# Performance work log

Measured on AMD Instinct MI355X. Metric: run time of the kernel, lower is better.

The kernel has to match this reference:

```python
"""Hybrid decoder trunk: YOCO-style dual path with multi-scale pooling mixers (A) followed by
dilated sliding-window attention mixers (B) that all read one shared K/V.

Input  x: (BATCH, SEQ, D_MODEL) float32, plus learned parameters.
Output   : (BATCH, SEQ, D_MODEL) after DEPTH layers and a final RMSNorm.

Layers 0..N_A-1 : x += W_out( [ScaleC * GroupLinear(MultiScaleCausalPool(u) - u)] * silu(gate) ),  [u|gate] = W_in(RMSNorm(x))
Shared K/V      : K = RoPE(RMSNorm(x_A) W_k), V = RMSNorm(x_A) W_v, computed once after the last A layer
Layers N_A..    : x += W_out( Merge_g[ DilatedWindowAttn_g(RoPE(q_g), K, V) ] * silu(gate) ), [q_1|q_2|q_3|gate] = W_in(RMSNorm(x))
"""
import math
import jax, jax.numpy as jnp
from jax import lax

D_MODEL = 2048
BATCH = 4
SEQ = 4096
DEPTH = 4

N_A_LAYERS = DEPTH // 2
N_B_LAYERS = DEPTH - N_A_LAYERS
RMS_EPS = 1e-6

E_A = D_MODEL
POOL_WINDOWS = (2, 4, 8, 16)
N_POOL_GROUPS = len(POOL_WINDOWS)
POOL_GROUP_DIM = E_A // N_POOL_GROUPS

HEAD_DIM = 128
HEADS_PER_GROUP = D_MODEL // HEAD_DIM
DILATED_PAIRS = ((128, 1), (512, 4), (2048, 16))
N_DIL_GROUPS = len(DILATED_PAIRS)
E_B = HEADS_PER_GROUP * HEAD_DIM
ROPE_THETA = 10000.0
NEG_INF = -1e30


def rmsnorm(x, g):
    xf = x.astype(jnp.float32)
    inv = lax.rsqrt(jnp.mean(xf * xf, axis=-1, keepdims=True) + RMS_EPS)
    return (xf * inv).astype(x.dtype) * g


def rope_tables(seq):
    inv_freq = 1.0 / (ROPE_THETA ** (jnp.arange(0, HEAD_DIM, 2, dtype=jnp.float32) / HEAD_DIM))
    ang = jnp.arange(seq, dtype=jnp.float32)[:, None] * inv_freq[None, :]
    return jnp.cos(ang), jnp.sin(ang)


def apply_rope(t, cos, sin):
    tf = t.astype(jnp.float32)
    t1, t2 = tf[..., : HEAD_DIM // 2], tf[..., HEAD_DIM // 2:]
    c, s = cos[None, :, None, :], sin[None, :, None, :]
    return jnp.concatenate([t1 * c - t2 * s, t2 * c + t1 * s], axis=-1).astype(t.dtype)


def multiscale_causal_pool(u):
    b, s, _ = u.shape
    u4 = u.reshape(b, s, N_POOL_GROUPS, POOL_GROUP_DIM)
    csum = jnp.cumsum(u4.astype(jnp.float32), axis=1)
    csum = jnp.concatenate([jnp.zeros_like(csum[:, :1]), csum], axis=1)
    win = jnp.asarray(POOL_WINDOWS, dtype=jnp.int32)
    t1 = jnp.arange(1, s + 1, dtype=jnp.int32)[:, None]
    lower = jnp.maximum(t1 - win[None, :], 0)
    c_lo = csum[:, lower, jnp.arange(N_POOL_GROUPS)[None, :], :]
    count = jnp.minimum(t1, win[None, :]).astype(jnp.float32)
    mean = (csum[:, 1:] - c_lo) / count[None, :, :, None]
    return (mean - u4.astype(jnp.float32)).astype(u.dtype)


def dilated_window_attention(q, k, v, window, dilation):
    """Causal dilated sliding window: query t attends to t, t-d, t-2d, ..., t-window.
    q, k, v: (B, S, H, hd). Returns out (B, S, H, hd) and log-denominator lse (B, S, H).
    Keys are gathered by stride: positions t = m*d + r are split into d residue classes,
    inside each class the pattern is a contiguous band of window//d previous positions,
    evaluated as banded blocks (query block n against key blocks n-1 and n)."""
    b, s, h, hd = q.shape
    d = dilation
    nb = window // dilation
    m = s // d
    nblk = -(-m // nb)
    m_pad = nblk * nb

    def residues(t):
        return t.reshape(b, m, d, h, hd).transpose(0, 2, 3, 1, 4)

    qr, kr, vr = residues(q), residues(k), residues(v)
    qb = jnp.pad(qr, ((0, 0), (0, 0), (0, 0), (0, m_pad - m), (0, 0))).reshape(b, d, h, nblk, nb, hd)
    kv_pad = ((0, 0), (0, 0), (0, 0), (nb, m_pad - m), (0, 0))
    kp = jnp.pad(kr, kv_pad).reshape(b, d, h, nblk + 1, nb, hd)
    vp = jnp.pad(vr, kv_pad).reshape(b, d, h, nblk + 1, nb, hd)
    kb = jnp.concatenate([kp[:, :, :, :-1], kp[:, :, :, 1:]], axis=4)
    vb = jnp.concatenate([vp[:, :, :, :-1], vp[:, :, :, 1:]], axis=4)

    scores = jnp.einsum('bdhnqc,bdhnkc->bdhnqk', qb, kb).astype(jnp.float32) * (1.0 / math.sqrt(hd))
    r_idx = jnp.arange(nb)[:, None]
    c_idx = jnp.arange(2 * nb)[None, :]
    band = (c_idx >= r_idx) & (c_idx <= r_idx + nb)
    blk = jnp.arange(nblk)[:, None, None]
    mask = band[None] & (blk * nb + c_idx[None] >= nb)
    scores = jnp.where(mask[None, None, None], scores, NEG_INF)
    lse = jax.nn.logsumexp(scores, axis=-1)
    p = jnp.exp(scores - lse[..., None]).astype(v.dtype)
    out = jnp.einsum('bdhnqk,bdhnkc->bdhnqc', p, vb)

    out = out.reshape(b, d, h, m_pad, hd)[:, :, :, :m]
    lse = lse.reshape(b, d, h, m_pad)[:, :, :, :m]
    out = out.transpose(0, 3, 1, 2, 4).reshape(b, s, h, hd)
    lse = lse.transpose(0, 3, 1, 2).reshape(b, s, h)
    return out, lse


def setup_inputs(seed: int = 0) -> dict:
    key = jax.random.key(seed)
    ks = jax.random.split(key, 13)
    f32 = jnp.float32
    x = jax.random.normal(ks[0], (BATCH, SEQ, D_MODEL), f32)
    norm_a = 1.0 + 0.1 * jax.random.normal(ks[1], (N_A_LAYERS, D_MODEL), f32)
    w_in_a = jax.random.normal(ks[2], (N_A_LAYERS, D_MODEL, 2 * E_A), f32) * D_MODEL ** -0.5
    w_grp_a = jax.random.normal(ks[3], (N_A_LAYERS, N_POOL_GROUPS, POOL_GROUP_DIM, POOL_GROUP_DIM), f32) * POOL_GROUP_DIM ** -0.5
    scale_a = 1.0 + 0.1 * jax.random.normal(ks[4], (N_A_LAYERS, E_A), f32)
    w_out_a = jax.random.normal(ks[5], (N_A_LAYERS, E_A, D_MODEL), f32) * E_A ** -0.5
    norm_kv = 1.0 + 0.1 * jax.random.normal(ks[6], (D_MODEL,), f32)
    w_k = jax.random.normal(ks[7], (D_MODEL, E_B), f32) * D_MODEL ** -0.5
    w_v = jax.random.normal(ks[8], (D_MODEL, E_B), f32) * D_MODEL ** -0.5
    norm_b = 1.0 + 0.1 * jax.random.normal(ks[9], (N_B_LAYERS, D_MODEL), f32)
    w_in_b = jax.random.normal(ks[10], (N_B_LAYERS, D_MODEL, N_DIL_GROUPS * E_B + E_B), f32) * D_MODEL ** -0.5
    w_out_b = jax.random.normal(ks[11], (N_B_LAYERS, E_B, D_MODEL), f32) * E_B ** -0.5
    norm_f = 1.0 + 0.1 * jax.random.normal(ks[12], (D_MODEL,), f32)
    return {"x": x, "norm_a": norm_a, "w_in_a": w_in_a, "w_grp_a": w_grp_a, "scale_a": scale_a,
            "w_out_a": w_out_a, "norm_kv": norm_kv, "w_k": w_k, "w_v": w_v, "norm_b": norm_b,
            "w_in_b": w_in_b, "w_out_b": w_out_b, "norm_f": norm_f}


def reference(x, norm_a, w_in_a, w_grp_a, scale_a, w_out_a, norm_kv, w_k, w_v, norm_b, w_in_b, w_out_b, norm_f):
    b, s, _ = x.shape
    cos, sin = rope_tables(s)
    k_shared = None
    v_shared = None
    for layer in range(DEPTH):
        if layer < N_A_LAYERS:
            i = layer
            hdn = rmsnorm(x, norm_a[i])
            proj = hdn @ w_in_a[i]
            u, gate = proj[..., :E_A], proj[..., E_A:]
            pooled = multiscale_causal_pool(u)
            y = jnp.einsum('bsgc,gcd->bsgd', pooled, w_grp_a[i]).reshape(b, s, E_A) * scale_a[i]
            x = x + (y * jax.nn.silu(gate)) @ w_out_a[i]
            if layer == N_A_LAYERS - 1:
                kv_in = rmsnorm(x, norm_kv)
                k_shared = apply_rope((kv_in @ w_k).reshape(b, s, HEADS_PER_GROUP, HEAD_DIM), cos, sin)
                v_shared = (kv_in @ w_v).reshape(b, s, HEADS_PER_GROUP, HEAD_DIM)
        else:
            i = layer - N_A_LAYERS
            hdn = rmsnorm(x, norm_b[i])
            proj = hdn @ w_in_b[i]
            q_all = proj[..., : N_DIL_GROUPS * E_B].reshape(b, s, N_DIL_GROUPS, HEADS_PER_GROUP, HEAD_DIM)
            gate = proj[..., N_DIL_GROUPS * E_B:]
            outs = []
            lses = []
            for g, (window, dilation) in enumerate(DILATED_PAIRS):
                q = apply_rope(q_all[:, :, g], cos, sin)
                o_g, lse_g = dilated_window_attention(q, k_shared, v_shared, window, dilation)
                outs.append(o_g)
                lses.append(lse_g)
            alpha = jax.nn.softmax(jnp.stack(lses, axis=0), axis=0)
            merged = jnp.sum(alpha[..., None].astype(x.dtype) * jnp.stack(outs, axis=0), axis=0)
            merged = merged.reshape(b, s, E_B)
            x = x + (merged * jax.nn.silu(gate)) @ w_out_b[i]
    return rmsnorm(x, norm_f)
```

## Files before the change

kernel.hip:

```cpp
#include <hip/hip_runtime.h>
#include <hip/hip_cooperative_groups.h>
#include <cstdio>
#include <cstdint>
namespace cg = cooperative_groups;
namespace pg8 {
#define PG8_LAS __attribute__((address_space(3)))
typedef unsigned short bf16_t;
typedef short bf16x8 __attribute__((ext_vector_type(8)));
typedef float f32x4 __attribute__((ext_vector_type(4)));
typedef unsigned u32x4 __attribute__((ext_vector_type(4)));
constexpr int BM = 256, BK = 64, HALF = 128, HTB = HALF * BK * 2  , STAGE_BYTES = 8 * HTB, NXCD = 8, WGM = 8;

__host__ __device__ __forceinline__ int lds_byte(int r, int c) { const int st = (r >> 4) * 2 + (c >> 5), rr = r & 15, cc = c & 31, ob = rr * 64 + cc * 2; return st * 1024 + (ob ^ (((ob >> 9) & 1) << 5)); }
__host__ __device__ __forceinline__ void stage_rc(int b, int& R, int& C) { const int st = b / 1024, sb = b % 1024, swz = sb ^ (((sb >> 9) & 1) << 5); R = (st >> 1) * 16 + swz / 64; C = (st & 1) * 32 + (swz % 64) / 2; }
__host__ __device__ __forceinline__ int perm32(int rho) { const int n = rho >> 4, i = rho & 15; return 8 * (i >> 2) + 4 * n + (i & 3); }

struct Unit { int pm, pn; };
struct Gemm { const bf16_t* A; const bf16_t* Bt; int M, N, K, lda, agrp, ldb, bmode; };

struct StaticOrder {
    int nM, nN, nwg, G, c;
    __host__ __device__ void init(int M, int N, int G_, int c_) { nM = M / BM; nN = N / BM; nwg = nM * nN; G = G_; c = c_; }
    __host__ __device__ bool next(int i, Unit& u) const {
        const long L = (long)i * G + c; if (L >= nwg) return false;
// ... 321 lines not shown
    LAS float* scr = (LAS float*)(lds + wave * 16384);
    const int gw = vcu * 8 + wave, NGW = G * 8;
    const float* norm_a = p.in[1]; const float* w_in_a = p.in[2]; const float* w_grp_a = p.in[3]; const float* w_out_a = p.in[5];
    { const float* x = p.in[0]; bf16_t* xb = (bf16_t*)(ws + WS_BUF0); float* ssq = (float*)(ws + WS_SSQ);
      for (int row = gw; row < T; row += NGW) { const f32x4* xr = (const f32x4*)(x + (size_t)row * D) + lane; float s = 0.f; u32x2* o = (u32x2*)(xb + (size_t)row * D) + lane;
#pragma unroll
          for (int j = 0; j < 8; ++j) { const f32x4 v = __builtin_nontemporal_load(xr + 64 * j); s += (v[0] * v[0] + v[1] * v[1]) + (v[2] * v[2] + v[3] * v[3]); u32x2 w; w.x = cvt_pk_bf16(v[0], v[1]); w.y = cvt_pk_bf16(v[2], v[3]); o[64 * j] = w; }
#pragma unroll
          for (int o2 = 1; o2 < 64; o2 <<= 1) s += __shfl_xor(s, o2);
          if (lane == 0) ssq[row] = s; }
      for (int i = (vcu * 512 + tid); i < 4 * T; i += G * 512) ssq[T + i] = 0.f;
    }
    { float* cosT = (float*)(ws + WS_COS); float* sinT = (float*)(ws + WS_SIN);
      for (int i = (vcu * 512 + tid); i < SEQ * 64; i += G * 512) { const int s = i >> 6, f = i & 63;
          const float inv_freq = (float)exp2(-(double)f * (13.287712379549449 / 64.0));
          const float ang = (float)s * inv_freq; double t = (double)ang * 0.15915494309189535; t -= floor(t); const float tf = (float)t;
          cosT[i] = __builtin_amdgcn_cosf(tf); sinT[i] = __builtin_amdgcn_sinf(tf); } }
    for (int i = 0; i < 2; ++i) {
        convert_job(w_in_a + (size_t)i * D * 2 * D, 2 * D, D, D, D, norm_a + i * D, (bf16_t*)(ow + (i ? WS_WINA1 : WS_WINA0)) + (size_t)D * D, false, gw, NGW, scr, lane);
        { const float* wsrc = w_in_a + (size_t)i * D * 2 * D; const float* gv = norm_a + i * D; bf16_t* wu = (bf16_t*)(ws + WS_WU) + (size_t)i * D * D;
          for (int it = vcu * 512 + tid; it < D * D / 8; it += G * 512) { const int k = it >> 8, c8 = (it & 255) * 8; const float gk = gv[k];
              const f32x4 a = __builtin_nontemporal_load((const f32x4*)(wsrc + (size_t)k * 2 * D + c8)) * gk, b = __builtin_nontemporal_load((const f32x4*)(wsrc + (size_t)k * 2 * D + c8 + 4)) * gk;
              u32x4 w; w.x = cvt_pk_bf16(a[0], a[1]); w.y = cvt_pk_bf16(a[2], a[3]); w.z = cvt_pk_bf16(b[0], b[1]); w.w = cvt_pk_bf16(b[2], b[3]);
              *(u32x4*)(wu + (size_t)k * D + c8) = w; } }
        convert_job(w_out_a + (size_t)i * D * D, D, 0, D, D, nullptr, (bf16_t*)(ow + (i ? WS_WOUTA1 : WS_WOUTA0)), false, gw, NGW, scr, lane);
    }
    {
      for (int it = gw; it < 1024; it += NGW) { const int mi = it >> 7, li = it & 127, kb = li >> 4, nb = li & 15; const int layer = mi >> 2, grp = mi & 3;
          bf16_t* dst = (bf16_t*)(ow + (layer ? WS_WG1 : WS_WG0)) + (size_t)grp * 512 * 512;
          transpose_item(w_grp_a + (size_t)mi * 512 * 512, 512, 32 * nb, nullptr, dst, 512, 32 * nb, scr, 64 * kb, lane); } }
}
__device__ __forceinline__ void convert_bweights(const Params& p, LAS unsigned char* lds, int lv, int LG) {
    const int tid = tid_l(), lane = tid & 63, wave = tid >> 6; unsigned char* ws = p.ws; unsigned char* ow = (unsigned char*)p.out;
    LAS float* scr = (LAS float*)(lds + wave * 16384); const int gw = lv * 8 + wave, NGW = LG * 8;
    const float* norm_kv = p.in[6]; const float* w_k = p.in[7]; const float* w_v = p.in[8]; const float* norm_b = p.in[9]; const float* w_in_b = p.in[10]; const float* w_out_b = p.in[11];
    bf16_t* sa = (bf16_t*)(ws + WS_SLOTA);
    convert_job(w_k, D, 0, D, D, norm_kv, sa, true, gw, NGW, scr, lane);
    convert_job(w_v, D, 0, D, D, norm_kv, sa + (size_t)D * D, false, gw, NGW, scr, lane);
    convert_job(w_in_b, 4 * D, 0, D, 3 * D, norm_b, sa + (size_t)2 * D * D, true, gw, NGW, scr, lane);
    convert_job(w_in_b, 4 * D, 3 * D, D, D, norm_b, sa + (size_t)5 * D * D, false, gw, NGW, scr, lane);
    convert_job(w_out_b, D, 0, D, D, nullptr, (bf16_t*)(ws + WS_WOUTB0), false, gw, NGW, scr, lane);
    bf16_t* sb = (bf16_t*)(ow + OUT_WINB1);
    convert_job(w_in_b + (size_t)D * 4 * D, 4 * D, 0, D, 3 * D, norm_b + D, sb, true, gw, NGW, scr, lane);
    convert_job(w_in_b + (size_t)D * 4 * D, 4 * D, 3 * D, D, D, norm_b + D, sb + (size_t)3 * D * D, false, gw, NGW, scr, lane);
    convert_job(w_out_b + (size_t)D * D, D, 0, D, D, nullptr, (bf16_t*)(ow + OUT_WOUTB1), false, gw, NGW, scr, lane);
}

__device__ __forceinline__ void pool_phase(const bf16_t* __restrict__ z, const bf16_t* __restrict__ sg, const float* __restrict__ scale, bf16_t* __restrict__ h, int lv, int LG, int half) {
    const int nthr = LG * 512;
    for (int it0 = lv * 512 + tid_l(); it0 < 256 * 256; it0 += nthr) { const int item = half * 256 * 256 + it0;
        const int cc = item & 255, seg = item >> 8; const int t0 = seg * 32, s0 = t0 & (SEQ - 1); const int w = 2 << (cc >> 6);
        const bf16_t* up = z + (size_t)t0 * D + cc * 8; const bf16_t* gp = sg + (size_t)t0 * D + cc * 8; bf16_t* pp = h + (size_t)t0 * D + cc * 8;
        const f32x4 sc0 = *(const f32x4*)(scale + cc * 8), sc1 = *(const f32x4*)(scale + cc * 8 + 4);
        const float scv[8] = {sc0[0], sc0[1], sc0[2], sc0[3], sc1[0], sc1[1], sc1[2], sc1[3]};
        float sum[8];
#pragma unroll
        for (int j = 0; j < 8; ++j) sum[j] = 0.f;
        if (s0 > 0) for (int k = 1; k < w; ++k) { const u32x4 v = *(const u32x4*)(up - (size_t)k * D);
            sum[0] += bf_lo(v.x); sum[1] += bf_hi(v.x); sum[2] += bf_lo(v.y); sum[3] += bf_hi(v.y); sum[4] += bf_lo(v.z); sum[5] += bf_hi(v.z); sum[6] += bf_lo(v.w); sum[7] += bf_hi(v.w); }
#pragma unroll 8
        for (int i = 0; i < 32; ++i) { const int s = s0 + i; const u32x4 v = *(const u32x4*)(up + (size_t)i * D), gq = *(const u32x4*)(gp + (size_t)i * D);
            float c[8] = {bf_lo(v.x), bf_hi(v.x), bf_lo(v.y), bf_hi(v.y), bf_lo(v.z), bf_hi(v.z), bf_lo(v.w), bf_hi(v.w)};
            const float gt[8] = {bf_lo(gq.x), bf_hi(gq.x), bf_lo(gq.y), bf_hi(gq.y), bf_lo(gq.z), bf_hi(gq.z), bf_lo(gq.w), bf_hi(gq.w)};
            const float rc = 1.0f / (float)((s + 1 < w) ? (s + 1) : w); float o[8];
#pragma unroll
            for (int j = 0; j < 8; ++j) { sum[j] += c[j]; o[j] = (sum[j] * rc - c[j]) * scv[j] * gt[j]; }
            u32x4 ov; ov.x = cvt_pk_bf16(o[0], o[1]); ov.y = cvt_pk_bf16(o[2], o[3]); ov.z = cvt_pk_bf16(o[4], o[5]); ov.w = cvt_pk_bf16(o[6], o[7]);
            *(u32x4*)(pp + (size_t)i * D) = ov;
            if (s - w + 1 >= 0) { const u32x4 r = *(const u32x4*)(up + (ptrdiff_t)(i - w + 1) * D);
                sum[0] -= bf_lo(r.x); sum[1] -= bf_hi(r.x); sum[2] -= bf_lo(r.y); sum[3] -= bf_hi(r.y); sum[4] -= bf_lo(r.z); sum[5] -= bf_hi(r.z); sum[6] -= bf_lo(r.w); sum[7] -= bf_hi(r.w); } }
    }
}

__device__ __forceinline__ void final_norm(const bf16_t* xb, float* out, const float* ssq, const float* gam, int lv, int LG, int half) {
    const int tidf = tid_l(); const int lane = tidf & 63, wave = tidf >> 6;
    for (int r0 = lv * 8 + wave; r0 < T / 2; r0 += LG * 8) { const int row = half * (T / 2) + r0; const float inv = rsqrtf(ssq[row] * (1.0f / D) + RMS_EPS); const u32x4* xr = (const u32x4*)(xb + (size_t)row * D) + lane; f32x4* orow = (f32x4*)(out + (size_t)row * D) + 2 * lane; const f32x4* gr = (const f32x4*)gam + 2 * lane;
#pragma unroll
        for (int j = 0; j < 4; ++j) { const u32x4 v = xr[64 * j]; const f32x4 g0 = gr[128 * j], g1 = gr[128 * j + 1];
            f32x4 a = (f32x4){bf_lo(v.x), bf_hi(v.x), bf_lo(v.y), bf_hi(v.y)}, b = (f32x4){bf_lo(v.z), bf_hi(v.z), bf_lo(v.w), bf_hi(v.w)};
            __builtin_nontemporal_store(a * inv * g0, orow + 128 * j); __builtin_nontemporal_store(b * inv * g1, orow + 128 * j + 1); } }
}

__device__ __forceinline__ s16x4 tr_read(unsigned addr) { s16x4 r; asm volatile("ds_read_b64_tr_b16 %0, %1" : "=&v"(r) : "v"(addr) : "memory"); return r; }
struct AUnit { int g, b, h, r, n; };
template <int PH> __device__ __forceinline__ AUnit attn_decode(int u, int half) {
    AUnit a; int bh;
    if (PH == 0) { const int k = u >> 7, x = (u >> 5) & 3, j = u & 31; a.g = 1 + (k & 1); bh = 32 * half + 4 * (k >> 1) + x; if (a.g == 1) { a.n = j & 7; a.r = j >> 3; } else { a.n = j & 1; a.r = j >> 1; } }
    else { a.g = 0; a.n = u & 31; a.r = 0; bh = 32 * half + (u >> 5); }
    a.b = bh >> 4; a.h = bh & 15; return a;
}
template <int IS_V> __device__ __forceinline__ void attn_dma(LAS unsigned char* tile, const bf16_t* src, const AUnit& a, int w, int lane) {
    const int dsh = 2 * a.g; const int rsub = lane >> 4, pc = lane & 15;
    const unsigned hbase = (unsigned)(((a.b * NH + a.h) * SEQ + a.r) * 256);
#pragma unroll
    for (int it = 0; it < 8; ++it) { const int row = 32 * w + 4 * it + rsub; int pk = (a.n - 1) * 128 + row; pk = pk < 0 ? 0 : pk;
        const int f = IS_V ? 2 * (row & 7) : (row & 15);
        const unsigned goff = hbase + ((unsigned)(pk * 256) << dsh) + 16u * (unsigned)(pc ^ f);
        __builtin_amdgcn_global_load_lds((const unsigned*)((const char*)src + (size_t)goff), (LAS unsigned*)(tile + (32 * w + 4 * it) * 256), 16, 0, 0); }
}
template <int OFF> __device__ __forceinline__ s16x4 tr_read_o(unsigned addr) { s16x4 r; asm volatile("ds_read_b64_tr_b16 %0, %1 offset:%2" : "=&v"(r) : "v"(addr), "i"(OFF) : "memory"); return r; }
template <int PH>
__device__ __forceinline__ void attn_phase(LAS unsigned char* lds, const bf16_t* Kb, const bf16_t* Vb, bf16_t* Qb, bf16_t* sg, float* lse, int vcu, int G, int half) {
    const int nunits = PH == 0 ? 2048 : 1024;
    int tid_ = threadIdx.x; asm volatile("" : "+v"(tid_));
    const int tid = tid_, w = __builtin_amdgcn_readfirstlane(tid >> 6), lane = tid & 63, ln = lane & 15, q = lane >> 4;
    const int i = 16 * w + ln;
    LAS unsigned char* Kt = lds; LAS unsigned char* Vt = lds + 65536;
    __syncthreads();
    for (int z = tid; z < 256; z += 512) *(LAS u32x4*)(Vt + 65536 + z * 16) = (u32x4){0u, 0u, 0u, 0u};
    const LAS unsigned char* kb4[4]; unsigned vb8[8];
    { const int k7 = (4 * q + (ln >> 2)) & 7;
#pragma unroll
      for (int c = 0; c < 4; ++c) kb4[c] = Kt + (16 * w + ln) * 256 + 16 * ((4 * c + q) ^ ln);
#pragma unroll
      for (int db = 0; db < 8; ++db) vb8[db] = (unsigned)(uintptr_t)Vt + (16 * w + 4 * q + (ln >> 2)) * 256 + 16 * ((ln & 3) >> 1) + 8 * (ln & 1) + 32 * (db ^ k7); }
    int u = vcu;
    if (u < nunits) {
        AUnit a = attn_decode<PH>(u, half);
        bf16x8 qn[4];
        attn_dma<0>(Kt, Kb, a, w, lane);
        { const int sq0 = ((a.n * 128 + i) << (2 * a.g)) + a.r; const bf16_t* qp0 = Qb + ((size_t)((a.g * 4 + a.b) * NH + a.h) * SEQ + sq0) * 128;
#pragma unroll
          for (int c = 0; c < 4; ++c) qn[c] = *(const bf16x8*)(qp0 + 32 * c + 8 * q); }
        for (;;) {
            const int dsh = 2 * a.g, n = a.n, g = a.g, h = a.h;
            const int sq = ((n * 128 + i) << dsh) + a.r; const size_t qrow = (size_t)(a.b * SEQ + sq);
            bf16_t* qp = Qb + ((size_t)((g * 4 + a.b) * NH + h) * SEQ + sq) * 128;
            asm volatile("s_waitcnt vmcnt(0)" ::: "memory");
            __syncthreads();
            attn_dma<1>(Vt, Vb, a, w, lane);
            bf16x8 qf[4];
#pragma unroll
            for (int c = 0; c < 4; ++c) qf[c] = qn[c];
            const int un = u + G; const bool has_next = un < nunits; AUnit an = a;
            if (has_next) an = attn_decode<PH>(un, half);
            f32x4 s[10];
            { bf16x8 kf[2][4];
#define AT_LOADK(buf, jt_) do { _Pragma("unroll") for (int c = 0; c < 4; ++c) kf[buf][c] = *(const LAS bf16x8*)(kb4[c] + 4096 * (jt_)); } while (0)
              AT_LOADK(0, 0);
#pragma unroll
              for (int jt = 0; jt < 9; ++jt) {
                  if (jt + 1 < 9) AT_LOADK((jt + 1) & 1, jt + 1);
                  __builtin_amdgcn_sched_barrier(0);
                  f32x4 acc = (f32x4){0.f, 0.f, 0.f, 0.f};
#pragma unroll
                  for (int c = 0; c < 4; ++c) acc = __builtin_amdgcn_mfma_f32_16x16x32_bf16(kf[jt & 1][c], qf[c], acc, 0, 0, 0);
                  s[jt] = acc;
                  __builtin_amdgcn_sched_barrier(0);
              }
#undef AT_LOADK
            }
            float mx = -1e30f; const int e0 = 4 * q - ln;
#pragma unroll
            for (int jt = 0; jt < 9; ++jt) { const int tl = w + jt; const bool tv = (tl < 16) && (n > 0 || tl >= 8);
#pragma unroll
                for (int j = 0; j < 4; ++j) { bool ok = tv; if (jt == 0) ok = ok && (e0 + j >= 0); if (jt == 8) ok = ok && (e0 + j <= 0);
                    const float v = ok ? s[jt][j] : -1e30f; s[jt][j] = v; mx = fmaxf(mx, v); } }
            mx = fmaxf(mx, __shfl_xor(mx, 16)); mx = fmaxf(mx, __shfl_xor(mx, 32));
            float l = 0.f;
#pragma unroll
            for (int jt = 0; jt < 9; ++jt)
#pragma unroll
                for (int j = 0; j < 4; ++j) { const float pv = __builtin_amdgcn_exp2f(s[jt][j] - mx); s[jt][j] = pv; l += pv; }
            s[9] = (f32x4){0.f, 0.f, 0.f, 0.f};
            l += __shfl_xor(l, 16); l += __shfl_xor(l, 32);
            u32x4 pbu[5];
#pragma unroll
            for (int ch = 0; ch < 5; ++ch) { pbu[ch].x = cvt_pk_bf16(s[2 * ch][0], s[2 * ch][1]); pbu[ch].y = cvt_pk_bf16(s[2 * ch][2], s[2 * ch][3]); pbu[ch].z = cvt_pk_bf16(s[2 * ch + 1][0], s[2 * ch + 1][1]); pbu[ch].w = cvt_pk_bf16(s[2 * ch + 1][2], s[2 * ch + 1][3]); }
            asm volatile("s_waitcnt vmcnt(0)" ::: "memory");
            __syncthreads();
            if (has_next) { attn_dma<0>(Kt, Kb, an, w, lane);
                const int sqn = ((an.n * 128 + i) << (2 * an.g)) + an.r; const bf16_t* qpn = Qb + ((size_t)((an.g * 4 + an.b) * NH + an.h) * SEQ + sqn) * 128;
#pragma unroll
                for (int c = 0; c < 4; ++c) qn[c] = *(const bf16x8*)(qpn + 32 * c + 8 * q); }
            u32x2 a1[8], a2[8], gg[8]; float L1 = 0.f, L2 = 0.f; bf16_t* gp = sg + qrow * D + h * 128;
            if (PH == 1) { const bf16_t* q1 = qp + (size_t)4 * NH * SEQ * 128; const bf16_t* q2 = qp + (size_t)8 * NH * SEQ * 128;
                L1 = lse[qrow * NH + h]; L2 = lse[(size_t)T * NH + qrow * NH + h];
#pragma unroll
                for (int db = 0; db < 8; ++db) { a1[db] = *(const u32x2*)(q1 + 16 * db + 4 * q); a2[db] = *(const u32x2*)(q2 + 16 * db + 4 * q); gg[db] = *(const u32x2*)(gp + 16 * db + 4 * q); } }
            f32x4 o[8];
#pragma unroll
            for (int db = 0; db < 8; ++db) o[db] = (f32x4){0.f, 0.f, 0.f, 0.f};
            { s16x4 lo[2][4], hi[2][4];
#define AT_TRISSUE(buf, st_) do { _Pragma("unroll") for (int d4 = 0; d4 < 4; ++d4) { lo[buf][d4] = tr_read_o<4096 * (2 * ((st_) >> 1))>(vb8[4 * ((st_) & 1) + d4]); hi[buf][d4] = tr_read_o<4096 * (2 * ((st_) >> 1) + 1)>(vb8[4 * ((st_) & 1) + d4]); } } while (0)
#define AT_PVSTEP(st_) do { \
                  if ((st_) + 1 < 10) { AT_TRISSUE(((st_) + 1) & 1, ((st_) + 1 < 10 ? (st_) + 1 : 9)); asm volatile("s_waitcnt lgkmcnt(8)" ::: "memory"); } \
                  else asm volatile("s_waitcnt lgkmcnt(0)" ::: "memory"); \
                  __builtin_amdgcn_sched_barrier(0); \
                  { union { u32x4 uu; bf16x8 v; } pb; pb.uu = pbu[(st_) >> 1]; \
                    _Pragma("unroll") for (int d4 = 0; d4 < 4; ++d4) { const bf16x8 vf = (bf16x8){lo[(st_) & 1][d4][0], lo[(st_) & 1][d4][1], lo[(st_) & 1][d4][2], lo[(st_) & 1][d4][3], hi[(st_) & 1][d4][0], hi[(st_) & 1][d4][1], hi[(st_) & 1][d4][2], hi[(st_) & 1][d4][3]}; \
                      o[4 * ((st_) & 1) + d4] = __builtin_amdgcn_mfma_f32_16x16x32_bf16(vf, pb.v, o[4 * ((st_) & 1) + d4], 0, 0, 0); } } \
                  __builtin_amdgcn_sched_barrier(0); } while (0)
              AT_TRISSUE(0, 0);
              AT_PVSTEP(0); AT_PVSTEP(1); AT_PVSTEP(2); AT_PVSTEP(3); AT_PVSTEP(4); AT_PVSTEP(5); AT_PVSTEP(6); AT_PVSTEP(7); AT_PVSTEP(8); AT_PVSTEP(9);
#undef AT_PVSTEP
#undef AT_TRISSUE
            }
            const float invl = 1.0f / l, L = mx + __builtin_amdgcn_logf(l);
            if (PH == 0) {
#pragma unroll
                for (int db = 0; db < 8; ++db) { u32x2 wv; wv.x = cvt_pk_bf16(o[db][0] * invl, o[db][1] * invl); wv.y = cvt_pk_bf16(o[db][2] * invl, o[db][3] * invl); *(u32x2*)(qp + 16 * db + 4 * q) = wv; }
                if (q == 0) lse[(size_t)(g - 1) * T * NH + qrow * NH + h] = L;
            } else {
                const float Lm = fmaxf(L, fmaxf(L1, L2));
                const float x0 = __builtin_amdgcn_exp2f(L - Lm), x1 = __builtin_amdgcn_exp2f(L1 - Lm), x2 = __builtin_amdgcn_exp2f(L2 - Lm); const float inv = 1.0f / (x0 + x1 + x2);
                const float w0 = x0 * inv * invl, w1 = x1 * inv, w2 = x2 * inv;
#pragma unroll
                for (int db = 0; db < 8; ++db) {
                    const float r0 = (w0 * o[db][0] + w1 * bf_lo(a1[db].x) + w2 * bf_lo(a2[db].x)) * bf_lo(gg[db].x), r1 = (w0 * o[db][1] + w1 * bf_hi(a1[db].x) + w2 * bf_hi(a2[db].x)) * bf_hi(gg[db].x);
                    const float r2 = (w0 * o[db][2] + w1 * bf_lo(a1[db].y) + w2 * bf_lo(a2[db].y)) * bf_lo(gg[db].y), r3 = (w0 * o[db][3] + w1 * bf_hi(a1[db].y) + w2 * bf_hi(a2[db].y)) * bf_hi(gg[db].y);
                    u32x2 wv; wv.x = cvt_pk_bf16(r0, r1); wv.y = cvt_pk_bf16(r2, r3); *(u32x2*)(gp + 16 * db + 4 * q) = wv; }
            }
            if (!has_next) break;
            u = un; a = an;
        }
    }
    __syncthreads();
}

#define XB_TMO      128
#define XB_XCNT(j)  (256  + 64 * (j))
#define XB_XSUB(j)  (1280 + 64 * (j))
#define XB_XGEN(j)  (2304 + 64 * (j))
#define XB_TOP      3328
#define XB_TOPGEN   3392
#define XCD_BAR_WORDS 3456
#define XB_SPIN_CAP (1u << 18)

__device__ __forceinline__ unsigned xb_ld(unsigned* p)              { return __hip_atomic_load(p, __ATOMIC_RELAXED, __HIP_MEMORY_SCOPE_AGENT); }
__device__ __forceinline__ unsigned xb_add(unsigned* p, unsigned v) { return __hip_atomic_fetch_add(p, v, __ATOMIC_RELAXED, __HIP_MEMORY_SCOPE_AGENT); }
__device__ __forceinline__ unsigned xb_xcc_id() { return (unsigned)__builtin_amdgcn_s_getreg((3 << 11) | 20) & 0xFu; }
#define XB_SPIN(cond, bar) do { unsigned _sp = 0; while (cond) { __builtin_amdgcn_s_sleep(1); \
    if ((++_sp & 255u) == 0u) { if (xb_ld(&(bar)[XB_TMO])) break; if (_sp > XB_SPIN_CAP) { atomicAdd(&(bar)[XB_TMO], 1u); break; } } } } while (0)

struct XcdBarrier {
    unsigned gsz;
    unsigned* bar; unsigned x;
    volatile LAS unsigned* st;
};

__device__ __forceinline__ XcdBarrier xcd_barrier_post(unsigned* bar, volatile LAS unsigned* st, unsigned gsz) {
    XcdBarrier b; b.gsz = gsz; b.bar = bar; b.x = xb_xcc_id(); b.st = st;
    if (threadIdx.x == 0) (void)xb_add(&bar[XB_XCNT(b.x)], 1u);
    return b;
}
__device__ __forceinline__ void xcd_barrier_complete(unsigned* bar, unsigned x, unsigned& nloc, unsigned& nx, unsigned G) {
    unsigned sum, cnt, mine, sp = 0u;
    for (;;) {
        sum = 0u; cnt = 0u; mine = 0u;
#pragma unroll
        for (unsigned j = 0; j < 16; ++j) { const unsigned c = xb_ld(&bar[XB_XCNT(j)]); sum += c; cnt += (c > 0u) ? 1u : 0u; mine = (j == x) ? c : mine; }
        if (sum == G) break;
        __builtin_amdgcn_s_sleep(1);
        if ((++sp & 255u) == 0u) { if (xb_ld(&bar[XB_TMO])) break; if (sp > XB_SPIN_CAP) { atomicAdd(&bar[XB_TMO], 1u); break; } }
    }
    nloc = mine > 0u ? mine : 1u; nx = cnt > 0u ? cnt : 1u;
}

__device__ __forceinline__ void xcd_barrier(const XcdBarrier& b) {
    asm volatile("s_waitcnt vmcnt(0)" ::: "memory");
    __syncthreads();
    if (threadIdx.x == 0) {
        unsigned* bar = b.bar;
        __builtin_amdgcn_s_waitcnt(0);
        unsigned nloc = b.st[0], nx = b.st[1];
        if (nloc == 0u) { xcd_barrier_complete(bar, b.x, nloc, nx, b.gsz); b.st[0] = nloc; b.st[1] = nx; }
        const unsigned old = xb_add(&bar[XB_XSUB(b.x)], 1u);
        const unsigned gen = old / nloc;
        if (old + 1u == (gen + 1u) * nloc) {
            __builtin_amdgcn_fence(__ATOMIC_RELEASE, "agent");
            asm volatile("s_waitcnt vmcnt(0)" ::: "memory");
            const unsigned og = xb_add(&bar[XB_TOP], 1u);
            const unsigned tg = og / nx;
            if (og + 1u == (tg + 1u) * nx) xb_add(&bar[XB_TOPGEN], 1u);
            else XB_SPIN(xb_ld(&bar[XB_TOPGEN]) == tg, bar);
            __builtin_amdgcn_fence(__ATOMIC_ACQUIRE, "agent");
            xb_add(&bar[XB_XGEN(b.x)], 1u);
            asm volatile("s_waitcnt vmcnt(0)" ::: "memory");
        } else {
            XB_SPIN(xb_ld(&bar[XB_XGEN(b.x)]) == gen, bar);
            __builtin_amdgcn_fence(__ATOMIC_ACQUIRE, "agent");
            asm volatile("s_waitcnt vmcnt(0)" ::: "memory");
        }
    }
    __syncthreads();
}

__device__ __forceinline__ void flag_set(unsigned* f) { __hip_atomic_store(f, 1u, __ATOMIC_RELEASE, __HIP_MEMORY_SCOPE_AGENT); }
__device__ __forceinline__ void flag_wait(unsigned* f) {
    if (threadIdx.x == 0) { unsigned sp = 0u;
        while (__hip_atomic_load(f, __ATOMIC_RELAXED, __HIP_MEMORY_SCOPE_AGENT) == 0u) { __builtin_amdgcn_s_sleep(4); if (++sp > (1u << 22)) break; }
        __builtin_amdgcn_fence(__ATOMIC_ACQUIRE, "agent"); asm volatile("s_waitcnt vmcnt(0)" ::: "memory"); }
    __syncthreads();
}
// ... 83 lines not shown
```

Measured before the change: 2.745 ms.

## Process two query blocks per attention unit sharing one staged K/V tile

Each attention work unit now covers 256 queries (two 128-query blocks) instead of 128, staging a 384-row K/V window once and having each wave compute two 16-row query tiles against overlapping key tiles. Global-to-LDS async DMA is replaced by register-staged loads that are written to swizzled LDS behind raw barriers, so the next unit's K prefetch overlaps with the PV stage. This halves the K/V traffic per query and the number of units, in exchange for higher register pressure from the doubled score and output accumulators and fewer units to balance across CUs.

```diff
diff --git a/kernel.hip b/kernel.hip
--- a/kernel.hip
+++ b/kernel.hip
@@ -427,134 +427,146 @@
 }
 
 __device__ __forceinline__ s16x4 tr_read(unsigned addr) { s16x4 r; asm volatile("ds_read_b64_tr_b16 %0, %1" : "=&v"(r) : "v"(addr) : "memory"); return r; }
-struct AUnit { int g, b, h, r, n; };
+struct AUnit { int g, b, h, r, np; };
 template <int PH> __device__ __forceinline__ AUnit attn_decode(int u, int half) {
     AUnit a; int bh;
-    if (PH == 0) { const int k = u >> 7, x = (u >> 5) & 3, j = u & 31; a.g = 1 + (k & 1); bh = 32 * half + 4 * (k >> 1) + x; if (a.g == 1) { a.n = j & 7; a.r = j >> 3; } else { a.n = j & 1; a.r = j >> 1; } }
-    else { a.g = 0; a.n = u & 31; a.r = 0; bh = 32 * half + (u >> 5); }
+    if (PH == 0) { const int k = u >> 7, x = (u >> 5) & 3, j = u & 31; bh = 32 * half + 4 * k + x; if (j < 16) { a.g = 1; a.r = j >> 2; a.np = j & 3; } else { a.g = 2; a.r = j - 16; a.np = 0; } }
+    else { a.g = 0; a.np = u & 15; a.r = 0; bh = 32 * half + (u >> 4); }
     a.b = bh >> 4; a.h = bh & 15; return a;
 }
-template <int IS_V> __device__ __forceinline__ void attn_dma(LAS unsigned char* tile, const bf16_t* src, const AUnit& a, int w, int lane) {
-    const int dsh = 2 * a.g; const int rsub = lane >> 4, pc = lane & 15;
-    const unsigned hbase = (unsigned)(((a.b * NH + a.h) * SEQ + a.r) * 256);
-#pragma unroll
-    for (int it = 0; it < 8; ++it) { const int row = 32 * w + 4 * it + rsub; int pk = (a.n - 1) * 128 + row; pk = pk < 0 ? 0 : pk;
-        const int f = IS_V ? 2 * (row & 7) : (row & 15);
-        const unsigned goff = hbase + ((unsigned)(pk * 256) << dsh) + 16u * (unsigned)(pc ^ f);
-        __builtin_amdgcn_global_load_lds((const unsigned*)((const char*)src + (size_t)goff), (LAS unsigned*)(tile + (32 * w + 4 * it) * 256), 16, 0, 0); }
+__device__ __forceinline__ void attn_issue(u32x4 (&st)[12], const bf16_t* src, const AUnit& a, int tid) {
+    const int dsh = 2 * a.g; const int c0 = tid >> 4, ch = tid & 15;
+    const unsigned rstep = (unsigned)(32 * 256) << dsh;
+    const unsigned voff0 = (unsigned)((((a.b * NH + a.h) * SEQ + a.r) * 128 + ch * 8) * 2) + (unsigned)((((2 * a.np - 1) * 128 + c0) * 256) << dsh);
+#pragma unroll
+    for (int it = 0; it < 12; ++it) { st[it] = (u32x4){0u, 0u, 0u, 0u};
+        if (a.np > 0 || it >= 4) st[it] = *(const u32x4*)((const char*)src + (size_t)(voff0 + (unsigned)it * rstep)); }
 }
 template <int OFF> __device__ __forceinline__ s16x4 tr_read_o(unsigned addr) { s16x4 r; asm volatile("ds_read_b64_tr_b16 %0, %1 offset:%2" : "=&v"(r) : "v"(addr), "i"(OFF) : "memory"); return r; }
+#define AT_RAWBAR() do { asm volatile("s_waitcnt lgkmcnt(0)" ::: "memory"); __builtin_amdgcn_s_barrier(); asm volatile("" ::: "memory"); } while (0)
 template <int PH>
 __device__ __forceinline__ void attn_phase(LAS unsigned char* lds, const bf16_t* Kb, const bf16_t* Vb, bf16_t* Qb, bf16_t* sg, float* lse, int vcu, int G, int half) {
-    const int nunits = PH == 0 ? 2048 : 1024;
+    const int nunits = PH == 0 ? 1024 : 512;
     int tid_ = threadIdx.x; asm volatile("" : "+v"(tid_));
     const int tid = tid_, w = __builtin_amdgcn_readfirstlane(tid >> 6), lane = tid & 63, ln = lane & 15, q = lane >> 4;
-    const int i = 16 * w + ln;
-    LAS unsigned char* Kt = lds; LAS unsigned char* Vt = lds + 65536;
-    __syncthreads();
-    for (int z = tid; z < 256; z += 512) *(LAS u32x4*)(Vt + 65536 + z * 16) = (u32x4){0u, 0u, 0u, 0u};
+    const int hh = w >> 2, jq = w & 3, T0 = 8 * hh + 2 * jq;
+    const int e0 = 4 * q - ln;
     const LAS unsigned char* kb4[4]; unsigned vb8[8];
     { const int k7 = (4 * q + (ln >> 2)) & 7;
 #pragma unroll
-      for (int c = 0; c < 4; ++c) kb4[c] = Kt + (16 * w + ln) * 256 + 16 * ((4 * c + q) ^ ln);
-#pragma unroll
-      for (int db = 0; db < 8; ++db) vb8[db] = (unsigned)(uintptr_t)Vt + (16 * w + 4 * q + (ln >> 2)) * 256 + 16 * ((ln & 3) >> 1) + 8 * (ln & 1) + 32 * (db ^ k7); }
+      for (int c = 0; c < 4; ++c) kb4[c] = lds + (16 * T0 + ln) * 256 + 16 * ((4 * c + q) ^ ln);
+#pragma unroll
+      for (int db = 0; db < 8; ++db) vb8[db] = (unsigned)(uintptr_t)lds + (16 * T0 + 4 * q + (ln >> 2)) * 256 + 16 * ((ln & 3) >> 1) + 8 * (ln & 1) + 32 * (db ^ k7); }
+    LAS unsigned char* kst = lds + (tid >> 4) * 256 + 16 * ((tid & 15) ^ ((tid >> 4) & 15));
+    LAS unsigned char* vst = lds + (tid >> 4) * 256 + 16 * ((tid & 15) ^ (2 * ((tid >> 4) & 7)));
+    __syncthreads();
     int u = vcu;
     if (u < nunits) {
         AUnit a = attn_decode<PH>(u, half);
-        bf16x8 qn[4];
-        attn_dma<0>(Kt, Kb, a, w, lane);
-        { const int sq0 = ((a.n * 128 + i) << (2 * a.g)) + a.r; const bf16_t* qp0 = Qb + ((size_t)((a.g * 4 + a.b) * NH + a.h) * SEQ + sq0) * 128;
-#pragma unroll
-          for (int c = 0; c < 4; ++c) qn[c] = *(const bf16x8*)(qp0 + 32 * c + 8 * q); }
+        u32x4 st[12];
+        attn_issue(st, Kb, a, tid);
         for (;;) {
-            const int dsh = 2 * a.g, n = a.n, g = a.g, h = a.h;
-            const int sq = ((n * 128 + i) << dsh) + a.r; const size_t qrow = (size_t)(a.b * SEQ + sq);
-            bf16_t* qp = Qb + ((size_t)((g * 4 + a.b) * NH + h) * SEQ + sq) * 128;
-            asm volatile("s_waitcnt vmcnt(0)" ::: "memory");
-            __syncthreads();
-            attn_dma<1>(Vt, Vb, a, w, lane);
-            bf16x8 qf[4];
-#pragma unroll
-            for (int c = 0; c < 4; ++c) qf[c] = qn[c];
+            const int dsh = 2 * a.g, np = a.np, g = a.g, h = a.h;
+            bf16x8 qf[2][4];
+#pragma unroll
+            for (int s2 = 0; s2 < 2; ++s2) { const int sq0 = ((((2 * np + hh) * 128 + 32 * jq + 16 * s2 + ln)) << dsh) + a.r; const bf16_t* qp0 = Qb + ((size_t)((g * 4 + a.b) * NH + h) * SEQ + sq0) * 128;
+#pragma unroll
+                for (int c = 0; c < 4; ++c) qf[s2][c] = *(const bf16x8*)(qp0 + 32 * c + 8 * q); }
+#pragma unroll
+            for (int it = 0; it < 12; ++it) *(LAS u32x4*)(kst + it * 8192) = st[it];
+            AT_RAWBAR();
+            attn_issue(st, Vb, a, tid);
             const int un = u + G; const bool has_next = un < nunits; AUnit an = a;
             if (has_next) an = attn_decode<PH>(un, half);
-            f32x4 s[10];
+            f32x4 s0[10], s1[10];
             { bf16x8 kf[2][4];
 #define AT_LOADK(buf, jt_) do { _Pragma("unroll") for (int c = 0; c < 4; ++c) kf[buf][c] = *(const LAS bf16x8*)(kb4[c] + 4096 * (jt_)); } while (0)
               AT_LOADK(0, 0);
 #pragma unroll
-              for (int jt = 0; jt < 9; ++jt) {
-                  if (jt + 1 < 9) AT_LOADK((jt + 1) & 1, jt + 1);
+              for (int jt = 0; jt < 10; ++jt) {
+                  if (jt + 1 < 10) AT_LOADK((jt + 1) & 1, jt + 1);
                   __builtin_amdgcn_sched_barrier(0);
-                  f32x4 acc = (f32x4){0.f, 0.f, 0.f, 0.f};
-#pragma unroll
-                  for (int c = 0; c < 4; ++c) acc = __builtin_amdgcn_mfma_f32_16x16x32_bf16(kf[jt & 1][c], qf[c], acc, 0, 0, 0);
-                  s[jt] = acc;
+                  if (jt < 9) { f32x4 acc = (f32x4){0.f, 0.f, 0.f, 0.f};
+#pragma unroll
+                      for (int c = 0; c < 4; ++c) acc = __builtin_amdgcn_mfma_f32_16x16x32_bf16(kf[jt & 1][c], qf[0][c], acc, 0, 0, 0);
+                      s0[jt] = acc; }
+                  if (jt > 0) { f32x4 acc = (f32x4){0.f, 0.f, 0.f, 0.f};
+#pragma unroll
+                      for (int c = 0; c < 4; ++c) acc = __builtin_amdgcn_mfma_f32_16x16x32_bf16(kf[jt & 1][c], qf[1][c], acc, 0, 0, 0);
+                      s1[jt] = acc; }
                   __builtin_amdgcn_sched_barrier(0);
               }
 #undef AT_LOADK
             }
-            float mx = -1e30f; const int e0 = 4 * q - ln;
-#pragma unroll
-            for (int jt = 0; jt < 9; ++jt) { const int tl = w + jt; const bool tv = (tl < 16) && (n > 0 || tl >= 8);
-#pragma unroll
-                for (int j = 0; j < 4; ++j) { bool ok = tv; if (jt == 0) ok = ok && (e0 + j >= 0); if (jt == 8) ok = ok && (e0 + j <= 0);
-                    const float v = ok ? s[jt][j] : -1e30f; s[jt][j] = v; mx = fmaxf(mx, v); } }
-            mx = fmaxf(mx, __shfl_xor(mx, 16)); mx = fmaxf(mx, __shfl_xor(mx, 32));
-            float l = 0.f;
-#pragma unroll
-            for (int jt = 0; jt < 9; ++jt)
-#pragma unroll
-                for (int j = 0; j < 4; ++j) { const float pv = __builtin_amdgcn_exp2f(s[jt][j] - mx); s[jt][j] = pv; l += pv; }
-            s[9] = (f32x4){0.f, 0.f, 0.f, 0.f};
-            l += __shfl_xor(l, 16); l += __shfl_xor(l, 32);
-            u32x4 pbu[5];
-#pragma unroll
-            for (int ch = 0; ch < 5; ++ch) { pbu[ch].x = cvt_pk_bf16(s[2 * ch][0], s[2 * ch][1]); pbu[ch].y = cvt_pk_bf16(s[2 * ch][2], s[2 * ch][3]); pbu[ch].z = cvt_pk_bf16(s[2 * ch + 1][0], s[2 * ch + 1][1]); pbu[ch].w = cvt_pk_bf16(s[2 * ch + 1][2], s[2 * ch + 1][3]); }
-            asm volatile("s_waitcnt vmcnt(0)" ::: "memory");
-            __syncthreads();
-            if (has_next) { attn_dma<0>(Kt, Kb, an, w, lane);
-                const int sqn = ((an.n * 128 + i) << (2 * an.g)) + an.r; const bf16_t* qpn = Qb + ((size_t)((an.g * 4 + an.b) * NH + an.h) * SEQ + sqn) * 128;
-#pragma unroll
-                for (int c = 0; c < 4; ++c) qn[c] = *(const bf16x8*)(qpn + 32 * c + 8 * q); }
-            u32x2 a1[8], a2[8], gg[8]; float L1 = 0.f, L2 = 0.f; bf16_t* gp = sg + qrow * D + h * 128;
-            if (PH == 1) { const bf16_t* q1 = qp + (size_t)4 * NH * SEQ * 128; const bf16_t* q2 = qp + (size_t)8 * NH * SEQ * 128;
-                L1 = lse[qrow * NH + h]; L2 = lse[(size_t)T * NH + qrow * NH + h];
-#pragma unroll
-                for (int db = 0; db < 8; ++db) { a1[db] = *(const u32x2*)(q1 + 16 * db + 4 * q); a2[db] = *(const u32x2*)(q2 + 16 * db + 4 * q); gg[db] = *(const u32x2*)(gp + 16 * db + 4 * q); } }
-            f32x4 o[8];
-#pragma unroll
-            for (int db = 0; db < 8; ++db) o[db] = (f32x4){0.f, 0.f, 0.f, 0.f};
+            s0[9] = (f32x4){0.f, 0.f, 0.f, 0.f}; s1[0] = (f32x4){0.f, 0.f, 0.f, 0.f};
+            float mx0 = -1e30f, mx1 = -1e30f;
+#pragma unroll
+            for (int jt = 0; jt < 10; ++jt) { const bool tv = (np > 0) || (T0 + jt >= 8);
+#pragma unroll
+                for (int j = 0; j < 4; ++j) {
+                    if (jt < 9) { bool ok = tv; if (jt == 0) ok = ok && (e0 + j >= 0); if (jt == 8) ok = ok && (e0 + j <= 0); const float v = ok ? s0[jt][j] : -1e30f; s0[jt][j] = v; mx0 = fmaxf(mx0, v); }
+                    if (jt > 0) { bool ok = tv; if (jt == 1) ok = ok && (e0 + j >= 0); if (jt == 9) ok = ok && (e0 + j <= 0); const float v = ok ? s1[jt][j] : -1e30f; s1[jt][j] = v; mx1 = fmaxf(mx1, v); } } }
+            mx0 = fmaxf(mx0, __shfl_xor(mx0, 16)); mx0 = fmaxf(mx0, __shfl_xor(mx0, 32)); mx1 = fmaxf(mx1, __shfl_xor(mx1, 16)); mx1 = fmaxf(mx1, __shfl_xor(mx1, 32));
+            float l0 = 0.f, l1 = 0.f;
+#pragma unroll
+            for (int jt = 0; jt < 10; ++jt)
+#pragma unroll
+                for (int j = 0; j < 4; ++j) { if (jt < 9) { const float pv = __builtin_amdgcn_exp2f(s0[jt][j] - mx0); s0[jt][j] = pv; l0 += pv; } if (jt > 0) { const float pv = __builtin_amdgcn_exp2f(s1[jt][j] - mx1); s1[jt][j] = pv; l1 += pv; } }
+            l0 += __shfl_xor(l0, 16); l0 += __shfl_xor(l0, 32); l1 += __shfl_xor(l1, 16); l1 += __shfl_xor(l1, 32);
+            u32x4 pb0[5], pb1[5];
+#pragma unroll
+            for (int ch = 0; ch < 5; ++ch) { pb0[ch].x = cvt_pk_bf16(s0[2 * ch][0], s0[2 * ch][1]); pb0[ch].y = cvt_pk_bf16(s0[2 * ch][2], s0[2 * ch][3]); pb0[ch].z = cvt_pk_bf16(s0[2 * ch + 1][0], s0[2 * ch + 1][1]); pb0[ch].w = cvt_pk_bf16(s0[2 * ch + 1][2], s0[2 * ch + 1][3]);
+                pb1[ch].x = cvt_pk_bf16(s1[2 * ch][0], s1[2 * ch][1]); pb1[ch].y = cvt_pk_bf16(s1[2 * ch][2], s1[2 * ch][3]); pb1[ch].z = cvt_pk_bf16(s1[2 * ch + 1][0], s1[2 * ch + 1][1]); pb1[ch].w = cvt_pk_bf16(s1[2 * ch + 1][2], s1[2 * ch + 1][3]); }
+            AT_RAWBAR();
+#pragma unroll
+            for (int it = 0; it < 12; ++it) *(LAS u32x4*)(vst + it * 8192) = st[it];
+            AT_RAWBAR();
+            if (has_next) attn_issue(st, Kb, an, tid);
+            f32x4 o0[8], o1[8];
+#pragma unroll
+            for (int db = 0; db < 8; ++db) { o0[db] = (f32x4){0.f, 0.f, 0.f, 0.f}; o1[db] = (f32x4){0.f, 0.f, 0.f, 0.f}; }
             { s16x4 lo[2][4], hi[2][4];
 #define AT_TRISSUE(buf, st_) do { _Pragma("unroll") for (int d4 = 0; d4 < 4; ++d4) { lo[buf][d4] = tr_read_o<4096 * (2 * ((st_) >> 1))>(vb8[4 * ((st_) & 1) + d4]); hi[buf][d4] = tr_read_o<4096 * (2 * ((st_) >> 1) + 1)>(vb8[4 * ((st_) & 1) + d4]); } } while (0)
 #define AT_PVSTEP(st_) do { \
                   if ((st_) + 1 < 10) { AT_TRISSUE(((st_) + 1) & 1, ((st_) + 1 < 10 ? (st_) + 1 : 9)); asm volatile("s_waitcnt lgkmcnt(8)" ::: "memory"); } \
                   else asm volatile("s_waitcnt lgkmcnt(0)" ::: "memory"); \
                   __builtin_amdgcn_sched_barrier(0); \
-                  { union { u32x4 uu; bf16x8 v; } pb; pb.uu = pbu[(st_) >> 1]; \
+                  { union { u32x4 uu; bf16x8 v; } pa, pc; pa.uu = pb0[(st_) >> 1]; pc.uu = pb1[(st_) >> 1]; \
                     _Pragma("unroll") for (int d4 = 0; d4 < 4; ++d4) { const bf16x8 vf = (bf16x8){lo[(st_) & 1][d4][0], lo[(st_) & 1][d4][1], lo[(st_) & 1][d4][2], lo[(st_) & 1][d4][3], hi[(st_) & 1][d4][0], hi[(st_) & 1][d4][1], hi[(st_) & 1][d4][2], hi[(st_) & 1][d4][3]}; \
-                      o[4 * ((st_) & 1) + d4] = __builtin_amdgcn_mfma_f32_16x16x32_bf16(vf, pb.v, o[4 * ((st_) & 1) + d4], 0, 0, 0); } } \
+                      o0[4 * ((st_) & 1) + d4] = __builtin_amdgcn_mfma_f32_16x16x32_bf16(vf, pa.v, o0[4 * ((st_) & 1) + d4], 0, 0, 0); \
+                      o1[4 * ((st_) & 1) + d4] = __builtin_amdgcn_mfma_f32_16x16x32_bf16(vf, pc.v, o1[4 * ((st_) & 1) + d4], 0, 0, 0); } } \
                   __builtin_amdgcn_sched_barrier(0); } while (0)
               AT_TRISSUE(0, 0);
               AT_PVSTEP(0); AT_PVSTEP(1); AT_PVSTEP(2); AT_PVSTEP(3); AT_PVSTEP(4); AT_PVSTEP(5); AT_PVSTEP(6); AT_PVSTEP(7); AT_PVSTEP(8); AT_PVSTEP(9);
 #undef AT_PVSTEP
 #undef AT_TRISSUE
             }
-            const float invl = 1.0f / l, L = mx + __builtin_amdgcn_logf(l);
-            if (PH == 0) {
-#pragma unroll
-                for (int db = 0; db < 8; ++db) { u32x2 wv; wv.x = cvt_pk_bf16(o[db][0] * invl, o[db][1] * invl); wv.y = cvt_pk_bf16(o[db][2] * invl, o[db][3] * invl); *(u32x2*)(qp + 16 * db + 4 * q) = wv; }
-                if (q == 0) lse[(size_t)(g - 1) * T * NH + qrow * NH + h] = L;
-            } else {
-                const float Lm = fmaxf(L, fmaxf(L1, L2));
-                const float x0 = __builtin_amdgcn_exp2f(L - Lm), x1 = __builtin_amdgcn_exp2f(L1 - Lm), x2 = __builtin_amdgcn_exp2f(L2 - Lm); const float inv = 1.0f / (x0 + x1 + x2);
-                const float w0 = x0 * inv * invl, w1 = x1 * inv, w2 = x2 * inv;
-#pragma unroll
-                for (int db = 0; db < 8; ++db) {
-                    const float r0 = (w0 * o[db][0] + w1 * bf_lo(a1[db].x) + w2 * bf_lo(a2[db].x)) * bf_lo(gg[db].x), r1 = (w0 * o[db][1] + w1 * bf_hi(a1[db].x) + w2 * bf_hi(a2[db].x)) * bf_hi(gg[db].x);
-                    const float r2 = (w0 * o[db][2] + w1 * bf_lo(a1[db].y) + w2 * bf_lo(a2[db].y)) * bf_lo(gg[db].y), r3 = (w0 * o[db][3] + w1 * bf_hi(a1[db].y) + w2 * bf_hi(a2[db].y)) * bf_hi(gg[db].y);
-                    u32x2 wv; wv.x = cvt_pk_bf16(r0, r1); wv.y = cvt_pk_bf16(r2, r3); *(u32x2*)(gp + 16 * db + 4 * q) = wv; }
+            AT_RAWBAR();
+#pragma unroll
+            for (int s2 = 0; s2 < 2; ++s2) {
+                const int sq = ((((2 * np + hh) * 128 + 32 * jq + 16 * s2 + ln)) << dsh) + a.r; const size_t qrow = (size_t)(a.b * SEQ + sq);
+                bf16_t* qp = Qb + ((size_t)((g * 4 + a.b) * NH + h) * SEQ + sq) * 128;
+                const float l = s2 ? l1 : l0, mx = s2 ? mx1 : mx0; const f32x4 (&o)[8] = s2 ? o1 : o0;
+                const float invl = 1.0f / l, L = mx + __builtin_amdgcn_logf(l);
+                if (PH == 0) {
+#pragma unroll
+                    for (int db = 0; db < 8; ++db) { u32x2 wv; wv.x = cvt_pk_bf16(o[db][0] * invl, o[db][1] * invl); wv.y = cvt_pk_bf16(o[db][2] * invl, o[db][3] * invl); *(u32x2*)(qp + 16 * db + 4 * q) = wv; }
+                    if (q == 0) lse[(size_t)(g - 1) * T * NH + qrow * NH + h] = L;
+                } else {
+                    bf16_t* gp = sg + qrow * D + h * 128; const bf16_t* q1 = qp + (size_t)4 * NH * SEQ * 128; const bf16_t* q2 = qp + (size_t)8 * NH * SEQ * 128;
+                    const float L1 = lse[qrow * NH + h], L2 = lse[(size_t)T * NH + qrow * NH + h];
+                    u32x2 a1[8], a2[8], gg[8];
+#pragma unroll
+                    for (int db = 0; db < 8; ++db) { a1[db] = *(const u32x2*)(q1 + 16 * db + 4 * q); a2[db] = *(const u32x2*)(q2 + 16 * db + 4 * q); gg[db] = *(const u32x2*)(gp + 16 * db + 4 * q); }
+                    const float Lm = fmaxf(L, fmaxf(L1, L2));
+                    const float x0 = __builtin_amdgcn_exp2f(L - Lm), x1 = __builtin_amdgcn_exp2f(L1 - Lm), x2 = __builtin_amdgcn_exp2f(L2 - Lm); const float inv = 1.0f / (x0 + x1 + x2);
+                    const float w0 = x0 * inv * invl, w1 = x1 * inv, w2 = x2 * inv;
+#pragma unroll
+                    for (int db = 0; db < 8; ++db) {
+                        const float r0 = (w0 * o[db][0] + w1 * bf_lo(a1[db].x) + w2 * bf_lo(a2[db].x)) * bf_lo(gg[db].x), r1 = (w0 * o[db][1] + w1 * bf_hi(a1[db].x) + w2 * bf_hi(a2[db].x)) * bf_hi(gg[db].x);
+                        const float r2 = (w0 * o[db][2] + w1 * bf_lo(a1[db].y) + w2 * bf_lo(a2[db].y)) * bf_lo(gg[db].y), r3 = (w0 * o[db][3] + w1 * bf_hi(a1[db].y) + w2 * bf_hi(a2[db].y)) * bf_hi(gg[db].y);
+                        u32x2 wv; wv.x = cvt_pk_bf16(r0, r1); wv.y = cvt_pk_bf16(r2, r3); *(u32x2*)(gp + 16 * db + 4 * q) = wv; }
+                }
             }
             if (!has_next) break;
             u = un; a = an;
```

Measured after the change: 2.730 ms. Within noise of the previous version (-0.6%).
